# Kernel optimization log

Measured on AMD Instinct MI355X. Metric: run time of the kernel, lower is better.

The kernel has to match this reference:

```python
import jax, jax.numpy as jnp
from jax import lax
import numpy as np

D_MODEL = 1024
BATCH = 2
SEQ = 8192
DEPTH = 2

N_MIXERS = 2
N_HEADS = 16
HEAD_DIM = D_MODEL // N_HEADS
N_KV_GROUPS = 2
HEADS_PER_GROUP = N_HEADS // N_KV_GROUPS
KV_DIM = N_KV_GROUPS * HEAD_DIM
N_BRANCH = 3
CMP_STRIDE = 16
CMP_BLOCK = 2 * CMP_STRIDE
CMP_HIDDEN = 256
SEL_BLOCK = 64
SEL_TOPK = 16
WINDOW = 512
Q_BLOCK = 128
ROPE_THETA = 10000.0
IN_SIZES = (D_MODEL,) + (KV_DIM,) * 6 + (N_BRANCH * N_HEADS,)
IN_COLS = sum(IN_SIZES)
POOL_WINDOWS = (2, 4, 8, 16)
N_POOL_GROUPS = len(POOL_WINDOWS)
POOL_GROUP_DIM = D_MODEL // N_POOL_GROUPS
D_FF = 2816
CONV_WIDTH = 3
NORM_EPS = 1e-6
NEG_INF = -1e30
FORCE_BONUS = 1e4


def rmsnorm(x, g):
    xf = x.astype(jnp.float32)
    y = xf * lax.rsqrt(jnp.mean(xf * xf, axis=-1, keepdims=True) + NORM_EPS)
    return (y * g.astype(jnp.float32)).astype(x.dtype)


def rope_tables(pos):
    inv = 1.0 / (ROPE_THETA ** (jnp.arange(0, HEAD_DIM, 2, dtype=jnp.float32) / HEAD_DIM))
    ang = pos.astype(jnp.float32)[:, None] * inv[None, :]
    return jnp.cos(ang), jnp.sin(ang)


def apply_rope(a, cos, sin):
    a1, a2 = jnp.split(a.astype(jnp.float32), 2, axis=-1)
    c, s = cos[:, None, :], sin[:, None, :]
    return jnp.concatenate([a1 * c - a2 * s, a1 * s + a2 * c], axis=-1).astype(a.dtype)


def masked_softmax(s, mask):
    s = jnp.where(mask, s.astype(jnp.float32), NEG_INF)
    return jax.nn.softmax(s, axis=-1) * jnp.any(mask, axis=-1, keepdims=True)


def compress_blocks(a, pos_emb, w1, b1, w2, b2):
    B, T, G, dh = a.shape
    c = a.reshape(B, T // CMP_STRIDE, CMP_STRIDE, G, dh)
    blocks = jnp.concatenate([c[:, :-1], c[:, 1:]], axis=2) + pos_emb[:, None, :]
    flat = blocks.transpose(0, 1, 3, 2, 4).reshape(B, T // CMP_STRIDE - 1, G, CMP_BLOCK * dh)
    return jax.nn.gelu(flat @ w1 + b1) @ w2 + b2


def cmp_sel_overlap(n_cmp, n_blk):
    j = np.arange(n_cmp)[:, None]
    s = np.arange(n_blk)[None, :]
    lo = np.maximum(j * CMP_STRIDE, s * SEL_BLOCK)
    hi = np.minimum(j * CMP_STRIDE + CMP_BLOCK, (s + 1) * SEL_BLOCK)
    return jnp.asarray(np.clip(hi - lo, 0, None) / CMP_BLOCK, dtype=jnp.float32)


def gather_blocks(blocks, sel):
    return jax.vmap(jax.vmap(lambda bl, idx: bl[idx]))(blocks, sel)


def nsa_mixer(h, w_in, ck_pos, ck_w1, ck_b1, ck_w2, ck_b2,
              cv_pos, cv_w1, cv_b1, cv_w2, cv_b2, w_out):
    B, T, _ = h.shape
    G, HG, dh = N_KV_GROUPS, HEADS_PER_GROUP, HEAD_DIM
    n_cmp = T // CMP_STRIDE - 1
    n_blk = T // SEL_BLOCK
    n_sel = min(SEL_TOPK, n_blk)
    n_chunks = T // Q_BLOCK
    scale = HEAD_DIM ** -0.5
    split_at = [int(v) for v in np.cumsum(IN_SIZES)[:-1]]
    q, k_c, v_c, k_s, v_s, k_w, v_w, g_logit = jnp.split(h @ w_in, split_at, axis=-1)
    q = q.reshape(B, T, N_HEADS, dh)
    k_c, v_c, k_s, v_s, k_w, v_w = [a.reshape(B, T, G, dh) for a in (k_c, v_c, k_s, v_s, k_w, v_w)]
    cos, sin = rope_tables(jnp.arange(T))
    q = apply_rope(q, cos, sin)
    k_s = apply_rope(k_s, cos, sin)
    k_w = apply_rope(k_w, cos, sin)
    kc = compress_blocks(k_c, ck_pos, ck_w1, ck_b1, ck_w2, ck_b2)
    vc = compress_blocks(v_c, cv_pos, cv_w1, cv_b1, cv_w2, cv_b2)
    cmp_end = jnp.arange(n_cmp) * CMP_STRIDE + (CMP_BLOCK - 1)
    ccos, csin = rope_tables(cmp_end)
    kc = apply_rope(kc, ccos, csin)
    qg = q.reshape(B, T, G, HG, dh).transpose(0, 2, 3, 1, 4)
    kc = kc.transpose(0, 2, 1, 3)
    vc = vc.transpose(0, 2, 1, 3)
    kb = k_s.transpose(0, 2, 1, 3).reshape(B, G, n_blk, SEL_BLOCK, dh)
    vb = v_s.transpose(0, 2, 1, 3).reshape(B, G, n_blk, SEL_BLOCK, dh)
    pad_w = ((0, 0), (0, 0), (WINDOW, 0), (0, 0))
    kw = jnp.pad(k_w.transpose(0, 2, 1, 3), pad_w)
    vw = jnp.pad(v_w.transpose(0, 2, 1, 3), pad_w)
    gates = jax.nn.sigmoid(g_logit).reshape(B, T, G, HG, N_BRANCH).transpose(0, 2, 3, 1, 4)
    overlap = cmp_sel_overlap(n_cmp, n_blk)
    blk_ids = jnp.arange(n_blk)
    win_off = jnp.arange(Q_BLOCK + WINDOW)
    sel_off = jnp.arange(SEL_BLOCK)

    def chunk(i):
        s0 = i * Q_BLOCK
        t = s0 + jnp.arange(Q_BLOCK)
        qb = lax.dynamic_slice_in_dim(qg, s0, Q_BLOCK, axis=3)
        m_c = cmp_end[None, :] <= t[:, None]
        p_c = masked_softmax(jnp.einsum('bghqd,bgnd->bghqn', qb, kc) * scale, m_c)
        o_c = jnp.einsum('bghqn,bgnd->bghqd', p_c.astype(vc.dtype), vc)
        imp = jnp.einsum('bghqn,ns->bgqs', p_c, overlap)
        cur = t // SEL_BLOCK
        forced = (blk_ids == 0) | (blk_ids == cur[:, None]) | (blk_ids == cur[:, None] - 1)
        score = jnp.where(blk_ids <= cur[:, None], imp + FORCE_BONUS * forced, NEG_INF)
        _, sel = lax.top_k(score, n_sel)
        kg = gather_blocks(kb, sel)
        vg = gather_blocks(vb, sel)
        tok = sel[..., None] * SEL_BLOCK + sel_off
        m_s = (tok <= t[:, None, None]).reshape(B, G, 1, Q_BLOCK, n_sel * SEL_BLOCK)
        s_s = jnp.einsum('bghqd,bgqnkd->bghqnk', qb, kg).reshape(B, G, HG, Q_BLOCK, n_sel * SEL_BLOCK)
        p_s = masked_softmax(s_s * scale, m_s).reshape(B, G, HG, Q_BLOCK, n_sel, SEL_BLOCK)
        o_s = jnp.einsum('bghqnk,bgqnkd->bghqd', p_s.astype(vg.dtype), vg)
        kwb = lax.dynamic_slice_in_dim(kw, s0, Q_BLOCK + WINDOW, axis=2)
        vwb = lax.dynamic_slice_in_dim(vw, s0, Q_BLOCK + WINDOW, axis=2)
        kpos = s0 - WINDOW + win_off
        m_w = (kpos[None, :] <= t[:, None]) & (kpos[None, :] > t[:, None] - WINDOW) & (kpos[None, :] >= 0)
        p_w = masked_softmax(jnp.einsum('bghqd,bgkd->bghqk', qb, kwb) * scale, m_w)
        o_w = jnp.einsum('bghqk,bgkd->bghqd', p_w.astype(vwb.dtype), vwb)
        gb = lax.dynamic_slice_in_dim(gates, s0, Q_BLOCK, axis=3)
        return gb[..., 0:1] * o_c + gb[..., 1:2] * o_s + gb[..., 2:3] * o_w

    o = lax.map(chunk, jnp.arange(n_chunks))
    o = o.transpose(1, 0, 4, 2, 3, 5).reshape(B, T, D_MODEL)
    return o @ w_out


def pool_mixer(h, pool_w, pool_b, pool_scale):
    B, T, _ = h.shape
    hf = h.astype(jnp.float32)
    csum = jnp.pad(jnp.cumsum(hf, axis=1), ((0, 0), (1, 0), (0, 0)))
    count_base = jnp.arange(1, T + 1, dtype=jnp.float32)[:, None]
    outs = []
    for g, w in enumerate(POOL_WINDOWS):
        sl = slice(g * POOL_GROUP_DIM, (g + 1) * POOL_GROUP_DIM)
        c = csum[..., sl]
        lag = jnp.pad(c, ((0, 0), (w - 1, 0), (0, 0)))[:, :T]
        count = jnp.minimum(count_base, float(w))
        outs.append((c[:, 1:] - lag) / count - hf[..., sl])
    pooled = jnp.stack(outs, axis=2)
    y = jnp.einsum('btgc,gcd->btgd', pooled, pool_w.astype(jnp.float32)) + pool_b
    return (y.reshape(B, T, D_MODEL) * pool_scale).astype(h.dtype)


def conv_ffn(h, w_up, conv_w, conv_b, w_down):
    u = h @ w_up
    T = u.shape[1]
    up = jnp.pad(u, ((0, 0), (CONV_WIDTH - 1, 0), (0, 0)))
    conv = sum(conv_w[k] * up[:, k:k + T] for k in range(CONV_WIDTH)) + conv_b
    gate, val = jnp.split(conv, 2, axis=-1)
    return (jax.nn.silu(gate) * val) @ w_down


def setup_inputs(seed: int = 0) -> dict:
    key = jax.random.key(seed)
    ks = iter(jax.random.split(key, 40))
    f32 = jnp.float32

    def w(shape, fan_in):
        return jax.random.normal(next(ks), shape, f32) * (fan_in ** -0.5)

    def gain(n):
        return 1.0 + 0.02 * jax.random.normal(next(ks), (n,), f32)

    def bias(shape):
        return 0.01 * jax.random.normal(next(ks), shape, f32)

    def ffn_params():
        return (gain(D_MODEL), w((D_MODEL, 2 * D_FF), D_MODEL),
                w((CONV_WIDTH, 2 * D_FF), CONV_WIDTH), bias((2 * D_FF,)),
                w((D_FF, D_MODEL), D_FF))

    x = jax.random.normal(next(ks), (BATCH, SEQ, D_MODEL), f32)
    norm_mix_0 = gain(D_MODEL)
    nsa_w_in = w((D_MODEL, IN_COLS), D_MODEL)
    cmp_k_pos = 0.02 * jax.random.normal(next(ks), (CMP_BLOCK, HEAD_DIM), f32)
    cmp_k_w1 = w((CMP_BLOCK * HEAD_DIM, CMP_HIDDEN), CMP_BLOCK * HEAD_DIM)
    cmp_k_b1 = bias((CMP_HIDDEN,))
    cmp_k_w2 = w((CMP_HIDDEN, HEAD_DIM), CMP_HIDDEN)
    cmp_k_b2 = bias((HEAD_DIM,))
    cmp_v_pos = 0.02 * jax.random.normal(next(ks), (CMP_BLOCK, HEAD_DIM), f32)
    cmp_v_w1 = w((CMP_BLOCK * HEAD_DIM, CMP_HIDDEN), CMP_BLOCK * HEAD_DIM)
    cmp_v_b1 = bias((CMP_HIDDEN,))
    cmp_v_w2 = w((CMP_HIDDEN, HEAD_DIM), CMP_HIDDEN)
    cmp_v_b2 = bias((HEAD_DIM,))
    nsa_w_out = w((D_MODEL, D_MODEL), D_MODEL)
    norm_ffn_0, ffn_up_0, ffn_conv_w_0, ffn_conv_b_0, ffn_down_0 = ffn_params()
    norm_mix_1 = gain(D_MODEL)
    pool_w = w((N_POOL_GROUPS, POOL_GROUP_DIM, POOL_GROUP_DIM), POOL_GROUP_DIM)
    pool_b = bias((N_POOL_GROUPS, POOL_GROUP_DIM))
    pool_scale = 1.0 + 0.1 * jax.random.normal(next(ks), (D_MODEL,), f32)
    norm_ffn_1, ffn_up_1, ffn_conv_w_1, ffn_conv_b_1, ffn_down_1 = ffn_params()
    norm_final = gain(D_MODEL)
    return {
        'x': x, 'norm_mix_0': norm_mix_0, 'nsa_w_in': nsa_w_in,
        'cmp_k_pos': cmp_k_pos, 'cmp_k_w1': cmp_k_w1, 'cmp_k_b1': cmp_k_b1,
        'cmp_k_w2': cmp_k_w2, 'cmp_k_b2': cmp_k_b2,
        'cmp_v_pos': cmp_v_pos, 'cmp_v_w1': cmp_v_w1, 'cmp_v_b1': cmp_v_b1,
        'cmp_v_w2': cmp_v_w2, 'cmp_v_b2': cmp_v_b2, 'nsa_w_out': nsa_w_out,
        'norm_ffn_0': norm_ffn_0, 'ffn_up_0': ffn_up_0, 'ffn_conv_w_0': ffn_conv_w_0,
        'ffn_conv_b_0': ffn_conv_b_0, 'ffn_down_0': ffn_down_0,
        'norm_mix_1': norm_mix_1, 'pool_w': pool_w, 'pool_b': pool_b, 'pool_scale': pool_scale,
        'norm_ffn_1': norm_ffn_1, 'ffn_up_1': ffn_up_1, 'ffn_conv_w_1': ffn_conv_w_1,
        'ffn_conv_b_1': ffn_conv_b_1, 'ffn_down_1': ffn_down_1, 'norm_final': norm_final,
    }


def reference(x, norm_mix_0, nsa_w_in, cmp_k_pos, cmp_k_w1, cmp_k_b1, cmp_k_w2, cmp_k_b2,
              cmp_v_pos, cmp_v_w1, cmp_v_b1, cmp_v_w2, cmp_v_b2, nsa_w_out,
              norm_ffn_0, ffn_up_0, ffn_conv_w_0, ffn_conv_b_0, ffn_down_0,
              norm_mix_1, pool_w, pool_b, pool_scale,
              norm_ffn_1, ffn_up_1, ffn_conv_w_1, ffn_conv_b_1, ffn_down_1, norm_final):
    mixers = [
        lambda h: nsa_mixer(h, nsa_w_in, cmp_k_pos, cmp_k_w1, cmp_k_b1, cmp_k_w2, cmp_k_b2,
# ... rest of the reference not shown
```

## Files before the change

kernel.hip:

```cpp
#include <hip/hip_runtime.h>
#include <hip/hip_cooperative_groups.h>
#include <cstdio>
#include <cstdint>
namespace cg = cooperative_groups;

#define LAS __attribute__((address_space(3)))
typedef unsigned short bf16_t;
typedef short bf16x8 __attribute__((ext_vector_type(8)));
typedef short s16x4 __attribute__((ext_vector_type(4)));
typedef float f32x4 __attribute__((ext_vector_type(4)));
typedef unsigned u32x4 __attribute__((ext_vector_type(4)));
typedef unsigned u32x2 __attribute__((ext_vector_type(2)));

constexpr int T = 8192, D = 1024, M = 16384, FF = 2816, UP = 5632, NIN = 2048;
constexpr float EPS = 1e-6f;
constexpr float QSCALE = 0.125f * 1.4426950408889634f;
constexpr size_t MiB = 1u << 20;
constexpr size_t WS_ROPE = 1 * MiB;
constexpr size_t WS_SSP = 3 * MiB;
constexpr size_t WS_C1P = 4 * MiB;
constexpr size_t WS_RSTD = 4 * MiB + 256 * 1024;
constexpr size_t WS_HB = 5 * MiB;
constexpr size_t WS_FB = 8 * MiB;
constexpr size_t WS_GATE = 11 * MiB;
// ... 23 lines not shown
__device__ __forceinline__ float xrow16_sum(float x) {
    auto s = __builtin_amdgcn_permlane16_swap(__float_as_uint(x), __float_as_uint(x), false, false); x = __uint_as_float(s[0]) + __uint_as_float(s[1]);
    auto t = __builtin_amdgcn_permlane32_swap(__float_as_uint(x), __float_as_uint(x), false, false); return __uint_as_float(t[0]) + __uint_as_float(t[1]); }
__device__ __forceinline__ float sum8(float x) { x += dppf<0xB1>(x); x += dppf<0x4E>(x); x += dppf<0x141>(x); return x; }
#define LDS_WAIT() asm volatile("s_waitcnt lgkmcnt(0)" ::: "memory")
#define WG_BAR() do { asm volatile("s_waitcnt lgkmcnt(0)" ::: "memory"); __builtin_amdgcn_s_barrier(); asm volatile("" ::: "memory"); } while (0)

namespace pg8 {
constexpr int BM = 256, BK = 64, HALF = 128, HTB = HALF * BK * 2, NXCD = 8, WGM = 8;
__host__ __device__ __forceinline__ int lds_byte(int r, int c) { const int st = (r >> 4) * 2 + (c >> 5), rr = r & 15, cc = c & 31, ob = rr * 64 + cc * 2; return st * 1024 + (ob ^ (((ob >> 9) & 1) << 5)); }
__host__ __device__ __forceinline__ void stage_rc(int b, int& R, int& C) { const int st = b / 1024, sb = b % 1024, swz = sb ^ (((sb >> 9) & 1) << 5); R = (st >> 1) * 16 + swz / 64; C = (st & 1) * 32 + (swz % 64) / 2; }
struct Unit { int pm, pn; };
struct Gemm { const bf16_t* A; const bf16_t* Bt; int M, N, K, lda, apn; };
struct StaticOrder {
    int nM, nN, nwg, G, c;
    __device__ __forceinline__ void init(int M_, int N_, int G_, int c_) { nM = M_ / BM; nN = N_ / BM; nwg = nM * nN; G = G_; c = c_; }
    __device__ __forceinline__ bool next(int i, Unit& u) const {
        const long L = (long)i * G + c; if (L >= nwg) return false;
        int wgid = (int)L; { const int q = nwg / NXCD, r = nwg % NXCD, xcd = wgid % NXCD, off = wgid / NXCD; wgid = (xcd < r ? xcd * (q + 1) : r * (q + 1) + (xcd - r) * q) + off; }
        const int nig = WGM * nN, gid = wgid / nig, fm = gid * WGM, gsz = (nM - fm) < WGM ? (nM - fm) : WGM;
        u.pm = fm + ((wgid % nig) % gsz); u.pn = (wgid % nig) / gsz; return true;
    }
};
template <class Epi>
__device__ __forceinline__ void gemm_phase(LAS unsigned char* lds, LAS unsigned char* ldsx, const Gemm g, const StaticOrder& S, const Epi& E) {
    int tid = threadIdx.x; asm volatile("" : "+v"(tid));
    const int wid = __builtin_amdgcn_readfirstlane(tid >> 6), lane = tid & 63, wr = wid >> 2, wc = wid & 3, fr = lane & 15, fq = lane >> 4;
    const int K = g.K, nt = K / BK;
    unsigned voffA[2], voffB[2];
#pragma unroll
    for (int i = 0; i < 2; ++i) { int R, C; stage_rc(tid * 16 + i * 8192, R, C); voffA[i] = (unsigned)(R * g.lda + C) * 2u; voffB[i] = (unsigned)(R * K + C) * 2u; }
    const size_t kstep = (size_t)(BK * 2);
// ... 36 lines not shown
        for (int t = 0; t < nt; t += 2) {
            const bool last = (t == nt - 2);
            const char* a1 = cA + (size_t)(t + 1) * kstep;
            const char* a2 = last ? nA : cA + (size_t)(t + 2) * kstep; const char* b2 = last ? nB : cB + (size_t)(t + 2) * kstep;
            const char* a3 = a2 + kstep; const char* b3 = b2 + kstep;
            PG8_LDB(B0, 0, 0); PG8_LDB(B1, 0, 1); PG8_SCHED; PG8_LDA(At, 0, 0); PG8_STAGE(PG8_SA(1, 1), a1 + hstepA, voffA);
            PG8_WAIT_V(8); PG8_WAIT_L(0); PG8_BAR; PG8_MMA(0, 0, At, B0); PG8_MMA(0, 1, At, B1); PG8_BAR; PG8_SCHED;
            PG8_LDA(At, 0, 1); PG8_STAGE(PG8_SB(0, 0), b2, voffB); PG8_STAGE(PG8_SB(0, 1), b2 + hstepB, voffB); PG8_STAGE(PG8_SA(0, 0), a2, voffA);
            PG8_WAIT_V(8); PG8_WAIT_L(0); PG8_BAR; PG8_MMA(1, 0, At, B0); PG8_MMA(1, 1, At, B1); PG8_BAR; PG8_SCHED;
            PG8_LDB(B0, 1, 0); PG8_LDB(B1, 1, 1); PG8_SCHED; PG8_LDA(At, 1, 0); PG8_STAGE(PG8_SA(0, 1), a2 + hstepA, voffA);
            PG8_WAIT_V(8); PG8_WAIT_L(0); PG8_BAR; PG8_MMA(0, 0, At, B0); PG8_MMA(0, 1, At, B1); PG8_BAR; PG8_SCHED;
            PG8_LDA(At, 1, 1); PG8_STAGE(PG8_SB(1, 0), b3, voffB); PG8_STAGE(PG8_SB(1, 1), b3 + hstepB, voffB); PG8_STAGE(PG8_SA(1, 0), a3, voffA);
            PG8_WAIT_V(8); PG8_WAIT_L(0); PG8_BAR; PG8_MMA(1, 0, At, B0); PG8_MMA(1, 1, At, B1); PG8_BAR; PG8_SCHED;
        }
        if (wr == 0) PG8_BAR;
        E(acc, cur, wr, wc, fr, fq, ldsx, tid);
        if (!has_next) break;
#pragma unroll
        for (int a = 0; a < 2; ++a)
#pragma unroll
            for (int b = 0; b < 2; ++b)
#pragma unroll
                for (int m = 0; m < 4; ++m)
#pragma unroll
                    for (int n = 0; n < 2; ++n) acc[a][b][m][n] = (f32x4){0.f, 0.f, 0.f, 0.f};
        cur = nxt; cA = nA; cB = nB; ++ui;
        if (wr == 1) PG8_BAR;
    }
    PG8_WAIT_V(0);
    PG8_BAR;
#undef PG8_SA
// ... 308 lines not shown
    const int nst = (nt + TPS - 1) / TPS;
    for (int j = 0; j < nst; ++j) {
        asm volatile("s_waitcnt vmcnt(0)" ::: "memory");
        WG_BAR();
#pragma unroll
        for (int hh = 0; hh < TPS; ++hh) if (TPS * (j + 1) + hh < nt) ATT_DMA(TPS * (j + 1) + hh, ((j + 1) & 1) * TPS + hh);
#pragma unroll 1
        for (int h = 0; h < TPS; ++h) {
        const int i = TPS * j + h; if (i >= nt) break;
        const int s = list[i];
        unsigned code = 0xffu; if (MODE == 2) code = (unsigned)__builtin_amdgcn_readfirstlane((int)codeL[i]);
        const LAS unsigned char* Kb = lds + OFF_K + ((j & 1) * TPS + h) * SLOT_B;
        const LAS unsigned char* Vb = Kb;
        int l2_ = lane; asm volatile("" : "+v"(l2_)); const int fr2 = l2_ & 15, fq2 = l2_ >> 4, swz = (fr2 >> 1) & 7;
        const int kb0 = fr2 * 128 + ((fq2 ^ swz) * 16), kb1 = kb0 ^ 64;
#pragma unroll
        for (int p = 0; p < 4; ++p) {
            const int ttA = 8 * w + 2 * p;
            const unsigned mA = (code >> (2 * p)) & 1u, mB = (code >> (2 * p + 1)) & 1u;
            if ((mA | mB) != 0u) {
            const int tt = ttA + (fr >> 3);
            float cinit;
            if (MODE == 1) cinit = lrow[p];
            else { const float mref = (mrow[p] < -1e29f) ? 0.f : mrow[p]; const bool colact = (MODE != 2) || (((fr >> 3) ? mB : mA) != 0u); cinit = colact ? -mref : -1e30f; }
            f32x4 sa[4];
#pragma unroll
            for (int mt = 0; mt < 4; ++mt) {
                sa[mt] = (f32x4){cinit, cinit, cinit, cinit};
#pragma unroll
                for (int ks = 0; ks < 2; ++ks) { const bf16x8 kf = *(const LAS bf16x8*)(Kb + (ks ? kb1 : kb0) + mt * 2048); sa[mt] = __builtin_amdgcn_mfma_f32_16x16x32_bf16(kf, qf[p][ks], sa[mt], 0, 0, 0); }
// ... 52 lines not shown
                        const bf16x8 vf = *(const LAS bf16x8*)(Vb + 8192 + (k2 ? kb1 : kb0) + d * 2048);
                        O[p][d] = __builtin_amdgcn_mfma_f32_16x16x32_bf16(vf, pf[k2], O[p][d], 0, 0, 0);
                    }
            }
            if (MODE == 1) {
#pragma unroll
                for (int mt = 0; mt < 4; ++mt) {
                    float a = pv[mt][0] + pv[mt][1] + pv[mt][2] + 0.5f * pv[mt][3], bn = 0.5f * pv[mt][3];
                    a = sum8(a); bn = sum8(bn);
                    const int sb = 16 * s + 4 * mt + fq;
                    if ((fr & 7) == 0) { (void)__hip_atomic_fetch_add(impL + tt * IMPW + sb, a, __ATOMIC_RELAXED, __HIP_MEMORY_SCOPE_WORKGROUP); (void)__hip_atomic_fetch_add(impL + tt * IMPW + sb + 1, bn, __ATOMIC_RELAXED, __HIP_MEMORY_SCOPE_WORKGROUP); }
                }
            }
            }
            __builtin_amdgcn_sched_barrier(0);
        }
        }
    }
    WG_BAR();
#undef ATT_DMA
}

__device__ __forceinline__ void unit(LAS unsigned char* lds, const Ctx& X, int b, int g, int c, int tid_in) {
    int tid = tid_in; asm volatile("" : "+v"(tid));
    const int lane = tid & 63, w = __builtin_amdgcn_readfirstlane(tid >> 6), fr = lane & 15, fq = lane >> 4;
    LAS int* list = (LAS int*)(lds + OFF_LIST);
    LAS unsigned* selm = (LAS unsigned*)(lds + OFF_SEL);
    LAS unsigned* uni = (LAS unsigned*)(lds + OFF_UNI);
    LAS float* impL = (LAS float*)(lds + OFF_IMP);
    LAS int* nl = (LAS int*)(lds + OFF_N);
// ... 153 lines not shown
            else XB_SPIN(xb_ld(&bar[XB_TOPGEN]) == tg, bar);
            __builtin_amdgcn_fence(__ATOMIC_ACQUIRE, "agent");
            xb_add(&bar[XB_XGEN(b.x)], 1u);
            asm volatile("s_waitcnt vmcnt(0)" ::: "memory");
        } else {
            XB_SPIN(xb_ld(&bar[XB_XGEN(b.x)]) == gen, bar);
            __builtin_amdgcn_fence(__ATOMIC_ACQUIRE, "agent");
            asm volatile("s_waitcnt vmcnt(0)" ::: "memory");
        }
    }
    __syncthreads();
}

struct Args { const float* in[29]; float* out; unsigned char* ws; float inv[32]; int ph_lo, ph_hi; };

__global__ void __launch_bounds__(512) mk_fwd(Args a) {
    extern __shared__ __attribute__((aligned(16))) unsigned char lds_raw[];
    LAS unsigned char* lds = (LAS unsigned char*)lds_raw;
    LAS unsigned char* ldsx = lds + LDS_RING;
    cg::grid_group grid = cg::this_grid();
    if (threadIdx.x < 2) ((volatile LAS unsigned*)(lds + LDS_BYTES - 16))[threadIdx.x] = 0u;
    __syncthreads();
    if (a.ph_hi == 0x7fff) grid.sync();
    const XcdBarrier xbar = xcd_barrier_post((unsigned*)a.ws, (volatile LAS unsigned*)(lds + LDS_BYTES - 16));
    const int tid = threadIdx.x, lane = tid & 63, wave = __builtin_amdgcn_readfirstlane(tid >> 6);
    const int G = gridDim.x, bx = blockIdx.x;
    unsigned char* ws = a.ws;
    float* cosT = (float*)(ws + WS_ROPE); float* sinT = cosT + T * 32;
    float* ssp = (float*)(ws + WS_SSP); float* c1p = (float*)(ws + WS_C1P); float* rstdv = (float*)(ws + WS_RSTD);
    float* HB = (float*)(ws + WS_HB); float* FB = (float*)(ws + WS_FB); float* gates = (float*)(ws + WS_GATE);
    bf16_t* Wt_in = (bf16_t*)(ws + WS_WIN); bf16_t* Wt_out = (bf16_t*)(ws + WS_WOUT);
    bf16_t* Wt_pool = (bf16_t*)(ws + WS_WPOOL); bf16_t* Wt_c1[2] = {(bf16_t*)(ws + WS_WC1K), (bf16_t*)(ws + WS_WC1V)}; bf16_t* Wt_c2[2] = {(bf16_t*)(ws + WS_WC2K), (bf16_t*)(ws + WS_WC2V)};
    bf16_t* XB = (bf16_t*)(ws + WS_XB); bf16_t* Qb = (bf16_t*)(ws + WS_Q);
    bf16_t* KC = (bf16_t*)(ws + WS_KC); bf16_t* VC = (bf16_t*)(ws + WS_VC); bf16_t* KS = (bf16_t*)(ws + WS_KS); bf16_t* VST = (bf16_t*)(ws + WS_VST); bf16_t* KW = (bf16_t*)(ws + WS_KW); bf16_t* VWT = (bf16_t*)(ws + WS_VWT);
    bf16_t* KCC = (bf16_t*)(ws + WS_KCC); bf16_t* VCT = (bf16_t*)(ws + WS_VCT); bf16_t* HID[2] = {(bf16_t*)(ws + WS_HIDK), (bf16_t*)(ws + WS_HIDV)};
    bf16_t* Ob = (bf16_t*)(ws + WS_O); bf16_t* ACT = (bf16_t*)(ws + WS_ACT); bf16_t* POOLED = (bf16_t*)(ws + WS_POOLED);
    float* out = a.out;
    const int lo = a.ph_lo, hi = a.ph_hi;
#define IN(k) (lo <= (k) && (k) < hi)
#define SEAM(k) do { if (IN(k) && IN((k) + 1)) xcd_barrier(xbar); } while (0)

    if (IN(0)) {
        LAS float* scr = (LAS float*)(lds + wave * 16384);
        const int gw = bx * 8 + wave, NGW = G * 8;
        constexpr int I_IN = 16 * 58, I_OUT = 16 * 32, I_UP = 16 * 176, I_DN = 44 * 32, I_PL = 4 * 8, I_C1 = 32 * 8, I_C2 = 4 * 2;
        constexpr int NIT = I_IN + I_OUT + 2 * I_UP + 2 * I_DN + 4 * I_PL + 2 * I_C1 + 2 * I_C2;
        for (int it = gw; it < NIT; it += NGW) {
            int r = it;
            if (r < I_IN) { transpose_item<1>(a.in[2], D, 1840, Wt_in, 0, a.in[1], scr, r, lane); continue; } r -= I_IN;
            if (r < I_OUT) { transpose_item<0>(a.in[13], D, D, Wt_out, 0, nullptr, scr, r, lane); continue; } r -= I_OUT;
            if (r < I_UP) { transpose_item<2>(a.in[15], D, UP, (bf16_t*)(ws + WS_WUP0), 0, a.in[14], scr, r, lane); continue; } r -= I_UP;
            if (r < I_UP) { transpose_item<2>(a.in[24], D, UP, (bf16_t*)(ws + WS_WUP1), 0, a.in[23], scr, r, lane); continue; } r -= I_UP;
            if (r < I_DN) { transpose_item<0>(a.in[18], FF, D, (bf16_t*)(ws + WS_WDN0), 0, nullptr, scr, r, lane); continue; } r -= I_DN;
            if (r < I_DN) { transpose_item<0>(a.in[27], FF, D, (bf16_t*)(ws + WS_WDN1), 0, nullptr, scr, r, lane); continue; } r -= I_DN;
            if (r < 4 * I_PL) { const int gi = r / I_PL; transpose_item<0>(a.in[20] + (size_t)gi * 65536, 256, 256, Wt_pool, gi * 256, nullptr, scr, r % I_PL, lane); continue; } r -= 4 * I_PL;
            if (r < I_C1) { transpose_item<0>(a.in[4], 2048, 256, Wt_c1[0], 0, nullptr, scr, r, lane); continue; } r -= I_C1;
            if (r < I_C1) { transpose_item<0>(a.in[9], 2048, 256, Wt_c1[1], 0, nullptr, scr, r, lane); continue; } r -= I_C1;
            if (r < I_C2) { transpose_item<3>(a.in[6], 256, 64, Wt_c2[0], 0, nullptr, scr, r, lane); continue; } r -= I_C2;
            transpose_item<3>(a.in[11], 256, 64, Wt_c2[1], 0, nullptr, scr, r, lane);
        }
        for (int m = gw; m < M; m += 2 * NGW) {
            const int m2 = m + NGW;
            const f32x4* xr = (const f32x4*)(a.in[0] + (size_t)m * D) + lane; const f32x4* xr2 = (const f32x4*)(a.in[0] + (size_t)m2 * D) + lane;
            f32x4 v[4], w[4];
#pragma unroll
            for (int j = 0; j < 4; ++j) { v[j] = xr[64 * j]; w[j] = (m2 < M) ? xr2[64 * j] : (f32x4){0.f, 0.f, 0.f, 0.f}; }
            unsigned long long* o8 = (unsigned long long*)(XB + (size_t)m * D) + lane; unsigned long long* o82 = (unsigned long long*)(XB + (size_t)m2 * D) + lane; float s1 = 0.f, s2 = 0.f;
#pragma unroll
            for (int j = 0; j < 4; ++j) {
                s1 += (v[j][0] * v[j][0] + v[j][1] * v[j][1]) + (v[j][2] * v[j][2] + v[j][3] * v[j][3]); o8[64 * j] = (unsigned long long)pk2(v[j][0], v[j][1]) | ((unsigned long long)pk2(v[j][2], v[j][3]) << 32);
                s2 += (w[j][0] * w[j][0] + w[j][1] * w[j][1]) + (w[j][2] * w[j][2] + w[j][3] * w[j][3]); if (m2 < M) o82[64 * j] = (unsigned long long)pk2(w[j][0], w[j][1]) | ((unsigned long long)pk2(w[j][2], w[j][3]) << 32);
            }
#pragma unroll
            for (int o = 1; o < 64; o <<= 1) { s1 += __shfl_xor(s1, o); s2 += __shfl_xor(s2, o); }
// ... 17 lines not shown
    if (IN(1)) {
        pg8::Gemm g{XB, Wt_in, M, NIN, D, D, 0}; pg8::StaticOrder S; S.init(M, NIN, G, bx);
        EpiIn E{rstdv, cosT, sinT, Qb, KC, VC, KS, VST, KW, VWT, gates};
        pg8::gemm_phase(lds, ldsx, g, S, E);
    }
    SEAM(1);
    if (IN(2)) {
        const int tid = threadIdx.x, lane = tid & 63, w = __builtin_amdgcn_readfirstlane(tid >> 6), fr = lane & 15, fq = lane >> 4;
        LAS float* c1s = (LAS float*)lds;
        LAS unsigned char* hidL = lds + 4096;
        for (int i = tid; i < 512; i += 512) { const int kv = i >> 8, n = i & 255; const float* b1 = a.in[kv ? 10 : 5]; float sv = b1[n]; for (int q = 0; q < 32; ++q) sv += c1p[(kv * 32 + q) * 256 + n]; c1s[i] = sv; }
        __syncthreads();
        for (int u = bx; u < 256; u += G) {
            const int kv = u >> 7, r0 = (u & 127) * 16;
            const bf16_t* Ap = (kv ? VC : KC) + (size_t)(r0 + fr) * 1024 + 8 * fq;
            const bf16_t* Bp = Wt_c1[kv] + (size_t)(32 * w + fr) * 2048 + 8 * fq;
            f32x4 h0 = (f32x4){0.f, 0.f, 0.f, 0.f}, h1 = h0;
#pragma unroll 1
            for (int k0 = 0; k0 < 2048; k0 += 256) {
                bf16x8 af[8], b0[8], b1f[8];
#pragma unroll
                for (int q = 0; q < 8; ++q) { af[q] = *(const bf16x8*)(Ap + k0 + 32 * q); b0[q] = *(const bf16x8*)(Bp + k0 + 32 * q); b1f[q] = *(const bf16x8*)(Bp + 16 * 2048 + k0 + 32 * q); }
#pragma unroll
                for (int q = 0; q < 8; ++q) { h0 = __builtin_amdgcn_mfma_f32_16x16x32_bf16(b0[q], af[q], h0, 0, 0, 0); h1 = __builtin_amdgcn_mfma_f32_16x16x32_bf16(b1f[q], af[q], h1, 0, 0, 0); }
            }
            { const int c0 = 32 * w + 8 * fq; float v[8];
#pragma unroll
              for (int e = 0; e < 8; ++e) { const float x = ((e >> 2) ? h1[e & 3] : h0[e & 3]) + c1s[kv * 256 + c0 + e]; const float y = 0.7978845608028654f * (x + 0.044715f * x * x * x); v[e] = x * sigmoidf_(2.0f * y); }
              u32x4 wv; wv.x = cvt_pk_bf16(v[0], v[1]); wv.y = cvt_pk_bf16(v[2], v[3]); wv.z = cvt_pk_bf16(v[4], v[5]); wv.w = cvt_pk_bf16(v[6], v[7]);
              *(LAS u32x4*)(hidL + fr * 528 + c0 * 2) = wv; }
            __syncthreads();
            if (w < 2) {
                const bf16_t* W2 = Wt_c2[kv] + (size_t)(32 * w + fr) * 256 + 8 * fq;
                f32x4 oA = (f32x4){0.f, 0.f, 0.f, 0.f}, oB = oA;
#pragma unroll
                for (int q = 0; q < 8; ++q) {
                    const bf16x8 hf = *(const LAS bf16x8*)(hidL + fr * 528 + (32 * q + 8 * fq) * 2);
                    const bf16x8 wa = *(const bf16x8*)(W2 + 32 * q), wb = *(const bf16x8*)(W2 + 16 * 256 + 32 * q);
                    oA = __builtin_amdgcn_mfma_f32_16x16x32_bf16(wa, hf, oA, 0, 0, 0); oB = __builtin_amdgcn_mfma_f32_16x16x32_bf16(wb, hf, oB, 0, 0, 0);
                }
                const float* b2 = a.in[kv ? 12 : 7]; const int d0 = 16 * w + 4 * fq; const int row = r0 + fr, j = row & 511;
                f32x4 a1 = oA + *(const f32x4*)(b2 + d0), a2 = oB + *(const f32x4*)(b2 + d0 + 32);
                if (j == 511) { a1 = (f32x4){0.f, 0.f, 0.f, 0.f}; a2 = a1; }
                if (!kv) {
                    const int pos = (j == 511) ? 0 : 16 * j + 31;
                    const f32x4 cs = *(const f32x4*)(cosT + pos * 32 + d0), sn = *(const f32x4*)(sinT + pos * 32 + d0);
                    const f32x4 o1 = a1 * cs - a2 * sn, o2 = a1 * sn + a2 * cs;
                    bf16_t* p = KCC + (size_t)row * 64 + d0;
// ... 2 lines not shown
                } else {
                    bf16_t* p = VCT + (size_t)(row >> 6) * 4096 + vperm(row & 63);
#pragma unroll
                    for (int e = 0; e < 4; ++e) { p[(d0 + e) * 64] = (bf16_t)(cvt_pk_bf16(a1[e], 0.f) & 0xffff); p[(d0 + 32 + e) * 64] = (bf16_t)(cvt_pk_bf16(a2[e], 0.f) & 0xffff); }
                }
            }
            __syncthreads();
        }
    }
    if (IN(2) && IN(4)) xcd_barrier(xbar);
    if (IN(4)) {
        att::Ctx X{Qb, KCC, VCT, KS, VST, KW, VWT, gates, Ob};
        for (int k = bx; k < 256; k += G) {
            for (int rep = 0; rep < 2; ++rep) { const int uu = rep ? 511 - k : k; const int c = 127 - (uu >> 2), bgi = uu & 3; att::unit(lds, X, bgi >> 1, bgi & 1, c, tid); }
        }
    }
    SEAM(4);
    if (IN(5)) {
        pg8::Gemm g{Ob, Wt_out, M, D, D, D, 0}; pg8::StaticOrder S; S.init(M, D, G, bx);
        EpiRes E{a.in[0], out, XB, ssp, nullptr, nullptr};
        pg8::gemm_phase(lds, ldsx, g, S, E);
    }
    SEAM(5);
#pragma unroll
    for (int L = 0; L < 2; ++L) {
        const int pb = 6 + 5 * L;
        const float* cw = a.in[L ? 25 : 16]; const float* cb = a.in[L ? 26 : 17];
        if (IN(pb)) {
            pg8::Gemm g{XB, (const bf16_t*)(ws + (L ? WS_WUP1 : WS_WUP0)), M, UP, D, D, 0}; pg8::StaticOrder S; S.init(M, UP, G, bx);
            EpiUp E{ssp, cw, cb, ACT, HB, FB};
            pg8::gemm_phase(lds, ldsx, g, S, E);
        }
        if (IN(pb) && IN(pb + 2)) xcd_barrier(xbar);
        if (IN(pb + 2)) {
            pg8::Gemm g{ACT, (const bf16_t*)(ws + (L ? WS_WDN1 : WS_WDN0)), M, D, FF, FF, 0}; pg8::StaticOrder S; S.init(M, D, G, bx);
            {
                int tf = threadIdx.x; asm volatile("" : "+v"(tf));
                pg8::Unit fu;
                for (int ui = 0; S.next(ui, fu); ++ui) {
                    const int pm = fu.pm; const bool hasp = (pm & 31) != 0;
                    const float* h = HB + (size_t)(hasp ? pm - 1 : pm) * 2 * UP; const float* f = FB + (size_t)pm * 2 * UP;
                    float hv[6][4], fv[6][4], wv[6][8];
#pragma unroll
                    for (int it = 0; it < 6; ++it) { const int cidx = tf + 512 * it; const int cc = cidx < FF ? cidx : FF - 1;
                        hv[it][0] = h[cc]; hv[it][1] = h[UP + cc]; hv[it][2] = h[FF + cc]; hv[it][3] = h[UP + FF + cc];
                        fv[it][0] = f[cc]; fv[it][1] = f[UP + cc]; fv[it][2] = f[FF + cc]; fv[it][3] = f[UP + FF + cc];
                        wv[it][0] = cw[cc]; wv[it][1] = cw[UP + cc]; wv[it][2] = cw[2 * UP + cc]; wv[it][3] = cb[cc];
                        wv[it][4] = cw[FF + cc]; wv[it][5] = cw[UP + FF + cc]; wv[it][6] = cw[2 * UP + FF + cc]; wv[it][7] = cb[FF + cc]; }
#pragma unroll
                    for (int it = 0; it < 6; ++it) { const int cidx = tf + 512 * it;
                        const float hg0 = hasp ? hv[it][0] : 0.f, hg1 = hasp ? hv[it][1] : 0.f, hv0 = hasp ? hv[it][2] : 0.f, hv1 = hasp ? hv[it][3] : 0.f;
                        const float fg0 = fv[it][0], fg1 = fv[it][1], fv0 = fv[it][2], fv1 = fv[it][3];
                        const float g0 = wv[it][3] + wv[it][0] * hg0 + wv[it][1] * hg1 + wv[it][2] * fg0;
                        const float g1 = wv[it][3] + wv[it][0] * hg1 + wv[it][1] * fg0 + wv[it][2] * fg1;
                        const float v0 = wv[it][7] + wv[it][4] * hv0 + wv[it][5] * hv1 + wv[it][6] * fv0;
                        const float v1 = wv[it][7] + wv[it][4] * hv1 + wv[it][5] * fv0 + wv[it][6] * fv1;
                        if (cidx < FF) { ACT[(size_t)(pm * 256) * FF + cidx] = (bf16_t)f2bf(g0 * sigmoidf_(g0) * v0); ACT[(size_t)(pm * 256 + 1) * FF + cidx] = (bf16_t)f2bf(g1 * sigmoidf_(g1) * v1); } }
                }
                asm volatile("s_waitcnt vmcnt(0)" ::: "memory"); __syncthreads();
            }
            if (L == 1 && G == 256) { EpiFinal E{out, a.in[28], (float*)(ws + WS_SSP + 512 * 1024), (unsigned*)(ws + 16384)}; pg8::gemm_phase(lds, ldsx, g, S, E); }
            else { EpiRes E{out, out, XB, ssp, nullptr, nullptr}; pg8::gemm_phase(lds, ldsx, g, S, E); }
        }
        if (!(L == 1 && G == 256)) SEAM(pb + 2);
        if (L == 0) {
            if (IN(9)) {
                LAS float* rsd = (LAS float*)lds;
                const float* gn = a.in[19];
                int tid = threadIdx.x; asm volatile("" : "+v"(tid));
                const int q = tid & 255, strip = tid >> 8, c4 = q * 4, wsz = 2 << (c4 >> 8), t0 = strip * 32;
                const f32x4 gv = *(const f32x4*)(gn + c4);
                for (int tile = bx; tile < 256; tile += G) {
                    const int r0 = tile * 64; const int tb = r0 & (T - 1);
                    __syncthreads();
                    if (tid < 80) { const int rr = r0 - 16 + tid; rsd[tid] = (tb - 16 + tid >= 0) ? row_rstd(ssp, 4, rr) : 0.f; }
// ... 23 lines not shown
            }
            SEAM(10);
        }
    }
    if (IN(14) && G != 256) {
        int t14 = threadIdx.x; asm volatile("" : "+v"(t14)); const int lane = t14 & 63, wave = __builtin_amdgcn_readfirstlane(t14 >> 6);
        const int gw = bx * 8 + wave, NGW = G * 8; const float* gn = a.in[28];
        for (int m = gw; m < M; m += NGW) {
            const float rs = row_rstd(ssp, 4, m); f32x4* xr = (f32x4*)(out + (size_t)m * D) + lane; const f32x4* gr = (const f32x4*)gn + lane;
#pragma unroll
            for (int j = 0; j < 4; ++j) xr[64 * j] = xr[64 * j] * rs * gr[64 * j];
        }
    }
#undef IN
#undef SEAM
}

extern "C" void kernel_launch(void* const* d_in, const int* in_sizes, int n_in, void* d_out, int out_size, void* d_ws, size_t ws_size, hipStream_t stream) {
    static int grid = 0;
    if (grid == 0) {
        int dev = 0, cus = 0, per_cu = 0;
        hipGetDevice(&dev); hipDeviceGetAttribute(&cus, hipDeviceAttributeMultiprocessorCount, dev);
        hipFuncSetAttribute((const void*)mk_fwd, hipFuncAttributeMaxDynamicSharedMemorySize, LDS_BYTES);
        hipOccupancyMaxActiveBlocksPerMultiprocessor(&per_cu, (const void*)mk_fwd, 512, LDS_BYTES);
        if (per_cu < 1) per_cu = 1;
        grid = cus * per_cu; if (grid > 256) grid = 256;
        (void)hipGetLastError();
    }
    Args a{};
    for (int i = 0; i < 29; ++i) a.in[i] = (const float*)d_in[i];
// ... 9 lines not shown
```

Before: 1.495 ms.

## Defer FFN weight transposes, add non-gathered attention fast path, split conv-act phase

When the grid is exactly 256 blocks, the FFN and pool weight transposes are moved out of phase 0 and run by half the blocks after the attention units, overlapping them with attention tail work. A separate fully unrolled attention inner loop is added for the non-gathered modes: it computes scores with a pre-initialised accumulator, masks, rescales, then does the PV MMAs. The conv/SiLU activation that fed the down-projection GEMM now runs as its own grid-strided phase behind an extra barrier instead of inside the GEMM prologue. Workspace pointers become macros and the GEMM inlining hints are removed, both aimed at register pressure. The cost is an extra grid barrier, more code size, and possible imbalance between blocks during the deferred work.

```diff
diff --git a/kernel.hip b/kernel.hip
--- a/kernel.hip
+++ b/kernel.hip
@@ -61,8 +61,8 @@
 struct Gemm { const bf16_t* A; const bf16_t* Bt; int M, N, K, lda, apn; };
 struct StaticOrder {
     int nM, nN, nwg, G, c;
-    __device__ __forceinline__ void init(int M_, int N_, int G_, int c_) { nM = M_ / BM; nN = N_ / BM; nwg = nM * nN; G = G_; c = c_; }
-    __device__ __forceinline__ bool next(int i, Unit& u) const {
+    __device__ void init(int M_, int N_, int G_, int c_) { nM = M_ / BM; nN = N_ / BM; nwg = nM * nN; G = G_; c = c_; }
+    __device__ bool next(int i, Unit& u) const {
         const long L = (long)i * G + c; if (L >= nwg) return false;
         int wgid = (int)L; { const int q = nwg / NXCD, r = nwg % NXCD, xcd = wgid % NXCD, off = wgid / NXCD; wgid = (xcd < r ? xcd * (q + 1) : r * (q + 1) + (xcd - r) * q) + off; }
         const int nig = WGM * nN, gid = wgid / nig, fm = gid * WGM, gsz = (nM - fm) < WGM ? (nM - fm) : WGM;
@@ -129,7 +129,8 @@
             PG8_WAIT_V(8); PG8_WAIT_L(0); PG8_BAR; PG8_MMA(1, 0, At, B0); PG8_MMA(1, 1, At, B1); PG8_BAR; PG8_SCHED;
         }
         if (wr == 0) PG8_BAR;
-        E(acc, cur, wr, wc, fr, fq, ldsx, tid);
+        { int t2 = threadIdx.x; asm volatile("" : "+v"(t2));
+          E(acc, cur, wr, wc, t2 & 15, (t2 & 63) >> 4, ldsx, t2); }
         if (!has_next) break;
 #pragma unroll
         for (int a = 0; a < 2; ++a)
@@ -468,6 +469,92 @@
         const LAS unsigned char* Vb = Kb;
         int l2_ = lane; asm volatile("" : "+v"(l2_)); const int fr2 = l2_ & 15, fq2 = l2_ >> 4, swz = (fr2 >> 1) & 7;
         const int kb0 = fr2 * 128 + ((fq2 ^ swz) * 16), kb1 = kb0 ^ 64;
+        if (MODE != 2) {
+            f32x4 sa[4][4];
+#pragma unroll
+            for (int p = 0; p < 4; ++p) {
+                const float cinit = (MODE == 1) ? lrow[p] : -((mrow[p] < -1e29f) ? 0.f : mrow[p]);
+#pragma unroll
+                for (int mt = 0; mt < 4; ++mt) sa[p][mt] = (f32x4){cinit, cinit, cinit, cinit};
+            }
+#pragma unroll
+            for (int mt = 0; mt < 4; ++mt)
+#pragma unroll
+                for (int ks = 0; ks < 2; ++ks) {
+                    const bf16x8 kf = *(const LAS bf16x8*)(Kb + (ks ? kb1 : kb0) + mt * 2048);
+#pragma unroll
+                    for (int p = 0; p < 4; ++p) sa[p][mt] = __builtin_amdgcn_mfma_f32_16x16x32_bf16(kf, qf[p][ks], sa[p][mt], 0, 0, 0);
+                }
+            bf16x8 pf[4][2];
+#pragma unroll
+            for (int p = 0; p < 4; ++p) {
+                const int ttA = 8 * w + 2 * p, tt = ttA + (fr >> 3);
+                bool needmask;
+                if (MODE <= 1) needmask = (((64 * c + ttA - 31) >> 4) - 64 * s) < 63;
+                else needmask = (s == c) || (c >= 8 && s == c - 8);
+                if (needmask) {
+                    int hi, lov = -1;
+                    if (MODE <= 1) { const int t = 64 * c + tt; hi = ((t - 31) >> 4) - 64 * s; }
+                    else { hi = (s == c) ? tt : 63; lov = (c >= 8 && s == c - 8) ? tt : -1; }
+#pragma unroll
+                    for (int mt = 0; mt < 4; ++mt)
+#pragma unroll
+                        for (int j = 0; j < 4; ++j) { const int kk = 16 * mt + 4 * fq + j; sa[p][mt][j] = (kk <= hi && kk > lov) ? sa[p][mt][j] : -1e30f; }
+                }
+                if (MODE != 1) {
+                    float mx = fmaxf(fmaxf(sa[p][0][0], sa[p][0][1]), sa[p][0][2]);
+                    mx = fmaxf(fmaxf(mx, sa[p][0][3]), sa[p][1][0]); mx = fmaxf(fmaxf(mx, sa[p][1][1]), sa[p][1][2]); mx = fmaxf(fmaxf(mx, sa[p][1][3]), sa[p][2][0]);
+                    mx = fmaxf(fmaxf(mx, sa[p][2][1]), sa[p][2][2]); mx = fmaxf(fmaxf(mx, sa[p][2][3]), sa[p][3][0]); mx = fmaxf(fmaxf(mx, sa[p][3][1]), sa[p][3][2]); mx = fmaxf(mx, sa[p][3][3]);
+                    mx = xrow16_max(mx);
+                    const bool uninit = mrow[p] < -1e29f;
+                    const bool resc = (mx > 8.0f) || (uninit && mx > -1e29f);
+                    if (__any(resc)) {
+                        const float delta = resc ? mx : 0.f;
+                        const float alpha = (resc && !uninit) ? ex2(-delta) : 1.0f;
+#pragma unroll
+                        for (int mt = 0; mt < 4; ++mt) sa[p][mt] = sa[p][mt] - delta;
+                        lrow[p] *= alpha;
+                        if (MODE >= 2) {
+#pragma unroll
+                            for (int d = 0; d < 4; ++d) O[p][d] *= alpha;
+                        }
+                        if (resc) mrow[p] = (uninit ? 0.f : mrow[p]) + delta;
+                    }
+                }
+#pragma unroll
+                for (int mt = 0; mt < 4; ++mt)
+#pragma unroll
+                    for (int j = 0; j < 4; ++j) sa[p][mt][j] = ex2(sa[p][mt][j]);
+                if (MODE != 1) { const f32x4 t4 = (sa[p][0] + sa[p][1]) + (sa[p][2] + sa[p][3]); lrow[p] += (t4[0] + t4[1]) + (t4[2] + t4[3]); }
+                if (MODE >= 1) {
+#pragma unroll
+                    for (int k2 = 0; k2 < 2; ++k2) {
+                        u32x4 wv; wv.x = cvt_pk_bf16(sa[p][2 * k2][0], sa[p][2 * k2][1]); wv.y = cvt_pk_bf16(sa[p][2 * k2][2], sa[p][2 * k2][3]); wv.z = cvt_pk_bf16(sa[p][2 * k2 + 1][0], sa[p][2 * k2 + 1][1]); wv.w = cvt_pk_bf16(sa[p][2 * k2 + 1][2], sa[p][2 * k2 + 1][3]);
+                        pf[p][k2] = __builtin_bit_cast(bf16x8, wv);
+                    }
+                }
+                if (MODE == 1) {
+#pragma unroll
+                    for (int mt = 0; mt < 4; ++mt) {
+                        float a = sa[p][mt][0] + sa[p][mt][1] + sa[p][mt][2] + 0.5f * sa[p][mt][3], bn = 0.5f * sa[p][mt][3];
+                        a = sum8(a); bn = sum8(bn);
+                        const int sb = 16 * s + 4 * mt + fq;
+                        if ((fr & 7) == 0) { (void)__hip_atomic_fetch_add(impL + tt * IMPW + sb, a, __ATOMIC_RELAXED, __HIP_MEMORY_SCOPE_WORKGROUP); (void)__hip_atomic_fetch_add(impL + tt * IMPW + sb + 1, bn, __ATOMIC_RELAXED, __HIP_MEMORY_SCOPE_WORKGROUP); }
+                    }
+                }
+            }
+            if (MODE >= 1) {
+#pragma unroll
+                for (int d = 0; d < 4; ++d)
+#pragma unroll
+                    for (int k2 = 0; k2 < 2; ++k2) {
+                        const bf16x8 vf = *(const LAS bf16x8*)(Vb + 8192 + (k2 ? kb1 : kb0) + d * 2048);
+#pragma unroll
+                        for (int p = 0; p < 4; ++p) O[p][d] = __builtin_amdgcn_mfma_f32_16x16x32_bf16(vf, pf[p][k2], O[p][d], 0, 0, 0);
+                    }
+            }
+            __builtin_amdgcn_sched_barrier(0);
+        } else {
 #pragma unroll
         for (int p = 0; p < 4; ++p) {
             const int ttA = 8 * w + 2 * p;
@@ -550,6 +637,7 @@
             }
             }
             __builtin_amdgcn_sched_barrier(0);
+        }
         }
         }
     }
@@ -733,6 +821,15 @@
 
 struct Args { const float* in[29]; float* out; unsigned char* ws; float inv[32]; int ph_lo, ph_hi; };
 
+constexpr int DI_UP = 16 * 176, DI_DN = 44 * 32, DI_PL = 4 * 8, N_DEFER = 2 * DI_UP + 2 * DI_DN + 4 * DI_PL;
+__device__ __forceinline__ void ffn_weight_item(const Args& a, unsigned char* ws, LAS float* scr, int r, int lane) {
+    if (r < DI_UP) { transpose_item<2>(a.in[15], D, UP, (bf16_t*)(ws + WS_WUP0), 0, a.in[14], scr, r, lane); return; } r -= DI_UP;
+    if (r < DI_UP) { transpose_item<2>(a.in[24], D, UP, (bf16_t*)(ws + WS_WUP1), 0, a.in[23], scr, r, lane); return; } r -= DI_UP;
+    if (r < DI_DN) { transpose_item<0>(a.in[18], FF, D, (bf16_t*)(ws + WS_WDN0), 0, nullptr, scr, r, lane); return; } r -= DI_DN;
+    if (r < DI_DN) { transpose_item<0>(a.in[27], FF, D, (bf16_t*)(ws + WS_WDN1), 0, nullptr, scr, r, lane); return; } r -= DI_DN;
+    const int gi = r / DI_PL; transpose_item<0>(a.in[20] + (size_t)gi * 65536, 256, 256, (bf16_t*)(ws + WS_WPOOL), gi * 256, nullptr, scr, r % DI_PL, lane);
+}
+
 __global__ void __launch_bounds__(512) mk_fwd(Args a) {
     extern __shared__ __attribute__((aligned(16))) unsigned char lds_raw[];
     LAS unsigned char* lds = (LAS unsigned char*)lds_raw;
@@ -745,38 +842,53 @@
     const int tid = threadIdx.x, lane = tid & 63, wave = __builtin_amdgcn_readfirstlane(tid >> 6);
     const int G = gridDim.x, bx = blockIdx.x;
     unsigned char* ws = a.ws;
-    float* cosT = (float*)(ws + WS_ROPE); float* sinT = cosT + T * 32;
-    float* ssp = (float*)(ws + WS_SSP); float* c1p = (float*)(ws + WS_C1P); float* rstdv = (float*)(ws + WS_RSTD);
-    float* HB = (float*)(ws + WS_HB); float* FB = (float*)(ws + WS_FB); float* gates = (float*)(ws + WS_GATE);
-    bf16_t* Wt_in = (bf16_t*)(ws + WS_WIN); bf16_t* Wt_out = (bf16_t*)(ws + WS_WOUT);
-    bf16_t* Wt_pool = (bf16_t*)(ws + WS_WPOOL); bf16_t* Wt_c1[2] = {(bf16_t*)(ws + WS_WC1K), (bf16_t*)(ws + WS_WC1V)}; bf16_t* Wt_c2[2] = {(bf16_t*)(ws + WS_WC2K), (bf16_t*)(ws + WS_WC2V)};
-    bf16_t* XB = (bf16_t*)(ws + WS_XB); bf16_t* Qb = (bf16_t*)(ws + WS_Q);
-    bf16_t* KC = (bf16_t*)(ws + WS_KC); bf16_t* VC = (bf16_t*)(ws + WS_VC); bf16_t* KS = (bf16_t*)(ws + WS_KS); bf16_t* VST = (bf16_t*)(ws + WS_VST); bf16_t* KW = (bf16_t*)(ws + WS_KW); bf16_t* VWT = (bf16_t*)(ws + WS_VWT);
-    bf16_t* KCC = (bf16_t*)(ws + WS_KCC); bf16_t* VCT = (bf16_t*)(ws + WS_VCT); bf16_t* HID[2] = {(bf16_t*)(ws + WS_HIDK), (bf16_t*)(ws + WS_HIDV)};
-    bf16_t* Ob = (bf16_t*)(ws + WS_O); bf16_t* ACT = (bf16_t*)(ws + WS_ACT); bf16_t* POOLED = (bf16_t*)(ws + WS_POOLED);
+#define cosT ((float*)(ws + WS_ROPE))
+#define sinT ((float*)(ws + WS_ROPE) + T * 32)
+#define ssp ((float*)(ws + WS_SSP))
+#define c1p ((float*)(ws + WS_C1P))
+#define rstdv ((float*)(ws + WS_RSTD))
+#define HB ((float*)(ws + WS_HB))
+#define FB ((float*)(ws + WS_FB))
+#define gates ((float*)(ws + WS_GATE))
+#define Wt_in ((bf16_t*)(ws + WS_WIN))
+#define Wt_out ((bf16_t*)(ws + WS_WOUT))
+#define Wt_pool ((bf16_t*)(ws + WS_WPOOL))
+#define Wt_c1 (kv ? (bf16_t*)(ws + WS_WC1V) : (bf16_t*)(ws + WS_WC1K))
+#define Wt_c2 (kv ? (bf16_t*)(ws + WS_WC2V) : (bf16_t*)(ws + WS_WC2K))
+#define XB ((bf16_t*)(ws + WS_XB))
+#define Qb ((bf16_t*)(ws + WS_Q))
+#define KC ((bf16_t*)(ws + WS_KC))
+#define VC ((bf16_t*)(ws + WS_VC))
+#define KS ((bf16_t*)(ws + WS_KS))
+#define VST ((bf16_t*)(ws + WS_VST))
+#define KW ((bf16_t*)(ws + WS_KW))
+#define VWT ((bf16_t*)(ws + WS_VWT))
+#define KCC ((bf16_t*)(ws + WS_KCC))
+#define VCT ((bf16_t*)(ws + WS_VCT))
+#define Ob ((bf16_t*)(ws + WS_O))
+#define ACT ((bf16_t*)(ws + WS_ACT))
+#define POOLED ((bf16_t*)(ws + WS_POOLED))
     float* out = a.out;
     const int lo = a.ph_lo, hi = a.ph_hi;
+    const bool defer = (G == 256);
 #define IN(k) (lo <= (k) && (k) < hi)
 #define SEAM(k) do { if (IN(k) && IN((k) + 1)) xcd_barrier(xbar); } while (0)
 
     if (IN(0)) {
         LAS float* scr = (LAS float*)(lds + wave * 16384);
         const int gw = bx * 8 + wave, NGW = G * 8;
-        constexpr int I_IN = 16 * 58, I_OUT = 16 * 32, I_UP = 16 * 176, I_DN = 44 * 32, I_PL = 4 * 8, I_C1 = 32 * 8, I_C2 = 4 * 2;
-        constexpr int NIT = I_IN + I_OUT + 2 * I_UP + 2 * I_DN + 4 * I_PL + 2 * I_C1 + 2 * I_C2;
+        constexpr int I_IN = 16 * 58, I_OUT = 16 * 32, I_C1 = 32 * 8, I_C2 = 4 * 2;
+        constexpr int NA = I_IN + I_OUT + 2 * I_C1 + 2 * I_C2;
+        const int NIT = NA + (defer ? 0 : N_DEFER);
         for (int it = gw; it < NIT; it += NGW) {
             int r = it;
             if (r < I_IN) { transpose_item<1>(a.in[2], D, 1840, Wt_in, 0, a.in[1], scr, r, lane); continue; } r -= I_IN;
             if (r < I_OUT) { transpose_item<0>(a.in[13], D, D, Wt_out, 0, nullptr, scr, r, lane); continue; } r -= I_OUT;
-            if (r < I_UP) { transpose_item<2>(a.in[15], D, UP, (bf16_t*)(ws + WS_WUP0), 0, a.in[14], scr, r, lane); continue; } r -= I_UP;
-            if (r < I_UP) { transpose_item<2>(a.in[24], D, UP, (bf16_t*)(ws + WS_WUP1), 0, a.in[23], scr, r, lane); continue; } r -= I_UP;
-            if (r < I_DN) { transpose_item<0>(a.in[18], FF, D, (bf16_t*)(ws + WS_WDN0), 0, nullptr, scr, r, lane); continue; } r -= I_DN;
-            if (r < I_DN) { transpose_item<0>(a.in[27], FF, D, (bf16_t*)(ws + WS_WDN1), 0, nullptr, scr, r, lane); continue; } r -= I_DN;
-            if (r < 4 * I_PL) { const int gi = r / I_PL; transpose_item<0>(a.in[20] + (size_t)gi * 65536, 256, 256, Wt_pool, gi * 256, nullptr, scr, r % I_PL, lane); continue; } r -= 4 * I_PL;
-            if (r < I_C1) { transpose_item<0>(a.in[4], 2048, 256, Wt_c1[0], 0, nullptr, scr, r, lane); continue; } r -= I_C1;
-            if (r < I_C1) { transpose_item<0>(a.in[9], 2048, 256, Wt_c1[1], 0, nullptr, scr, r, lane); continue; } r -= I_C1;
-            if (r < I_C2) { transpose_item<3>(a.in[6], 256, 64, Wt_c2[0], 0, nullptr, scr, r, lane); continue; } r -= I_C2;
-            transpose_item<3>(a.in[11], 256, 64, Wt_c2[1], 0, nullptr, scr, r, lane);
+            if (r < I_C1) { transpose_item<0>(a.in[4], 2048, 256, (bf16_t*)(ws + WS_WC1K), 0, nullptr, scr, r, lane); continue; } r -= I_C1;
+            if (r < I_C1) { transpose_item<0>(a.in[9], 2048, 256, (bf16_t*)(ws + WS_WC1V), 0, nullptr, scr, r, lane); continue; } r -= I_C1;
+            if (r < I_C2) { transpose_item<3>(a.in[6], 256, 64, (bf16_t*)(ws + WS_WC2K), 0, nullptr, scr, r, lane); continue; } r -= I_C2;
+            if (r < I_C2) { transpose_item<3>(a.in[11], 256, 64, (bf16_t*)(ws + WS_WC2V), 0, nullptr, scr, r, lane); continue; } r -= I_C2;
+            ffn_weight_item(a, ws, scr, r, lane);
         }
         for (int m = gw; m < M; m += 2 * NGW) {
             const int m2 = m + NGW;
@@ -824,7 +936,7 @@
         for (int u = bx; u < 256; u += G) {
             const int kv = u >> 7, r0 = (u & 127) * 16;
             const bf16_t* Ap = (kv ? VC : KC) + (size_t)(r0 + fr) * 1024 + 8 * fq;
-            const bf16_t* Bp = Wt_c1[kv] + (size_t)(32 * w + fr) * 2048 + 8 * fq;
+            const bf16_t* Bp = Wt_c1 + (size_t)(32 * w + fr) * 2048 + 8 * fq;
             f32x4 h0 = (f32x4){0.f, 0.f, 0.f, 0.f}, h1 = h0;
 #pragma unroll 1
             for (int k0 = 0; k0 < 2048; k0 += 256) {
@@ -841,7 +953,7 @@
               *(LAS u32x4*)(hidL + fr * 528 + c0 * 2) = wv; }
             __syncthreads();
             if (w < 2) {
-                const bf16_t* W2 = Wt_c2[kv] + (size_t)(32 * w + fr) * 256 + 8 * fq;
+                const bf16_t* W2 = Wt_c2 + (size_t)(32 * w + fr) * 256 + 8 * fq;
                 f32x4 oA = (f32x4){0.f, 0.f, 0.f, 0.f}, oB = oA;
 #pragma unroll
                 for (int q = 0; q < 8; ++q) {
@@ -874,6 +986,11 @@
         for (int k = bx; k < 256; k += G) {
             for (int rep = 0; rep < 2; ++rep) { const int uu = rep ? 511 - k : k; const int c = 127 - (uu >> 2), bgi = uu & 3; att::unit(lds, X, bgi >> 1, bgi & 1, c, tid); }
         }
+        if (defer && bx < 128) {
+            int td = threadIdx.x; asm volatile("" : "+v"(td)); const int dl = td & 63, dw = __builtin_amdgcn_readfirstlane(td >> 6);
+            LAS float* scr = (LAS float*)(lds + dw * 16384);
+            for (int it = bx * 8 + dw; it < N_DEFER; it += 1024) ffn_weight_item(a, ws, scr, it, dl);
+        }
     }
     SEAM(4);
     if (IN(5)) {
@@ -891,34 +1008,24 @@
             EpiUp E{ssp, cw, cb, ACT, HB, FB};
             pg8::gemm_phase(lds, ldsx, g, S, E);
         }
-        if (IN(pb) && IN(pb + 2)) xcd_barrier(xbar);
+        SEAM(pb);
+        if (IN(pb + 1)) {
+            for (int i = bx * 512 + tid; i < 64 * FF; i += G * 512) {
+                const int pm = i / FF, cidx = i % FF;
+                float hg0 = 0.f, hg1 = 0.f, hv0 = 0.f, hv1 = 0.f;
+                if (pm & 31) { const float* h = HB + (size_t)(pm - 1) * 2 * UP; hg0 = h[cidx]; hg1 = h[UP + cidx]; hv0 = h[FF + cidx]; hv1 = h[UP + FF + cidx]; }
+                const float* f = FB + (size_t)pm * 2 * UP; const float fg0 = f[cidx], fg1 = f[UP + cidx], fv0 = f[FF + cidx], fv1 = f[UP + FF + cidx];
+                const float g0 = cb[cidx] + cw[cidx] * hg0 + cw[UP + cidx] * hg1 + cw[2 * UP + cidx] * fg0;
+                const float g1 = cb[cidx] + cw[cidx] * hg1 + cw[UP + cidx] * fg0 + cw[2 * UP + cidx] * fg1;
+                const float v0 = cb[FF + cidx] + cw[FF + cidx] * hv0 + cw[UP + FF + cidx] * hv1 + cw[2 * UP + FF + cidx] * fv0;
+                const float v1 = cb[FF + cidx] + cw[FF + cidx] * hv1 + cw[UP + FF + cidx] * fv0 + cw[2 * UP + FF + cidx] * fv1;
+                ACT[(size_t)(pm * 256) * FF + cidx] = (bf16_t)f2bf(g0 * sigmoidf_(g0) * v0);
+                ACT[(size_t)(pm * 256 + 1) * FF + cidx] = (bf16_t)f2bf(g1 * sigmoidf_(g1) * v1);
+            }
+        }
+        SEAM(pb + 1);
         if (IN(pb + 2)) {
             pg8::Gemm g{ACT, (const bf16_t*)(ws + (L ? WS_WDN1 : WS_WDN0)), M, D, FF, FF, 0}; pg8::StaticOrder S; S.init(M, D, G, bx);
-            {
-                int tf = threadIdx.x; asm volatile("" : "+v"(tf));
-                pg8::Unit fu;
-                for (int ui = 0; S.next(ui, fu); ++ui) {
-                    const int pm = fu.pm; const bool hasp = (pm & 31) != 0;
-                    const float* h = HB + (size_t)(hasp ? pm - 1 : pm) * 2 * UP; const float* f = FB + (size_t)pm * 2 * UP;
-                    float hv[6][4], fv[6][4], wv[6][8];
-#pragma unroll
-                    for (int it = 0; it < 6; ++it) { const int cidx = tf + 512 * it; const int cc = cidx < FF ? cidx : FF - 1;
-                        hv[it][0] = h[cc]; hv[it][1] = h[UP + cc]; hv[it][2] = h[FF + cc]; hv[it][3] = h[UP + FF + cc];
-                        fv[it][0] = f[cc]; fv[it][1] = f[UP + cc]; fv[it][2] = f[FF + cc]; fv[it][3] = f[UP + FF + cc];
-                        wv[it][0] = cw[cc]; wv[it][1] = cw[UP + cc]; wv[it][2] = cw[2 * UP + cc]; wv[it][3] = cb[cc];
-                        wv[it][4] = cw[FF + cc]; wv[it][5] = cw[UP + FF + cc]; wv[it][6] = cw[2 * UP + FF + cc]; wv[it][7] = cb[FF + cc]; }
-#pragma unroll
-                    for (int it = 0; it < 6; ++it) { const int cidx = tf + 512 * it;
-                        const float hg0 = hasp ? hv[it][0] : 0.f, hg1 = hasp ? hv[it][1] : 0.f, hv0 = hasp ? hv[it][2] : 0.f, hv1 = hasp ? hv[it][3] : 0.f;
-                        const float fg0 = fv[it][0], fg1 = fv[it][1], fv0 = fv[it][2], fv1 = fv[it][3];
-                        const float g0 = wv[it][3] + wv[it][0] * hg0 + wv[it][1] * hg1 + wv[it][2] * fg0;
-                        const float g1 = wv[it][3] + wv[it][0] * hg1 + wv[it][1] * fg0 + wv[it][2] * fg1;
-                        const float v0 = wv[it][7] + wv[it][4] * hv0 + wv[it][5] * hv1 + wv[it][6] * fv0;
-                        const float v1 = wv[it][7] + wv[it][4] * hv1 + wv[it][5] * fv0 + wv[it][6] * fv1;
-                        if (cidx < FF) { ACT[(size_t)(pm * 256) * FF + cidx] = (bf16_t)f2bf(g0 * sigmoidf_(g0) * v0); ACT[(size_t)(pm * 256 + 1) * FF + cidx] = (bf16_t)f2bf(g1 * sigmoidf_(g1) * v1); } }
-                }
-                asm volatile("s_waitcnt vmcnt(0)" ::: "memory"); __syncthreads();
-            }
             if (L == 1 && G == 256) { EpiFinal E{out, a.in[28], (float*)(ws + WS_SSP + 512 * 1024), (unsigned*)(ws + 16384)}; pg8::gemm_phase(lds, ldsx, g, S, E); }
             else { EpiRes E{out, out, XB, ssp, nullptr, nullptr}; pg8::gemm_phase(lds, ldsx, g, S, E); }
         }
@@ -972,6 +1079,32 @@
     }
 #undef IN
 #undef SEAM
+#undef cosT
+#undef sinT
+#undef ssp
+#undef c1p
+#undef rstdv
+#undef HB
+#undef FB
+#undef gates
+#undef Wt_in
+#undef Wt_out
+#undef Wt_pool
+#undef Wt_c1
+#undef Wt_c2
+#undef XB
+#undef Qb
+#undef KC
+#undef VC
+#undef KS
+#undef VST
+#undef KW
+#undef VWT
+#undef KCC
+#undef VCT
+#undef Ob
+#undef ACT
+#undef POOLED
 }
 
 extern "C" void kernel_launch(void* const* d_in, const int* in_sizes, int n_in, void* d_out, int out_size, void* d_ws, size_t ws_size, hipStream_t stream) {
```

Measured after the change: 1.473 ms. About the same (-1.5%).
